# Optimization experiments

Measured on AMD Instinct MI355X. Metric: run time of the kernel, lower is better.

## Reference

```python
"""Hybrid decoder layer stack (Hymba-style parallel head groups).

Each layer:
  1. mixer sub-layer: h = x + W_out[ concat(yA, yB) ] on RMSNorm(x), where one combined
     input projection feeds two parallel head groups:
       A: short gated convolution  yA = B * conv3(C * v) * silu(gA)
       B: Griffin RG-LRU branch   yB = RGLRU(conv4(xb)) * silu(gB)
  2. memory cross-attention sub-layer: h = h + XAttn(RMSNorm(h), RMSNorm(mem)), 4 heads.
A final RMSNorm is applied after the stack.

Inputs:  x (BATCH, SEQ, D_MODEL), mem (BATCH, 256, D_MODEL), per-layer parameters stacked on a
leading DEPTH axis.
Output:  (BATCH, SEQ, D_MODEL).
"""
import jax, jax.numpy as jnp
from jax import lax
import numpy as np

D_MODEL = 2048
BATCH = 1
SEQ = 8192
DEPTH = 1

N_MEM = 256
WIDTH_A = D_MODEL
WIDTH_B = D_MODEL
MIX_WIDTH = WIDTH_A + WIDTH_B
HEAD_DIM = 128
N_HEADS_B = WIDTH_B // HEAD_DIM
CONV_WIDTH_A = 3
CONV_WIDTH_B = 4
LRU_C = 8.0
XATTN_HEADS = 4
XATTN_HEAD_DIM = D_MODEL // XATTN_HEADS
IN_COLS = 4 * WIDTH_A + 2 * WIDTH_B
RMS_EPS = 1e-6


def rms_norm(x, g):
    xf = x.astype(jnp.float32)
    y = xf * lax.rsqrt(jnp.mean(xf * xf, axis=-1, keepdims=True) + RMS_EPS)
    return (y * g.astype(jnp.float32)).astype(x.dtype)


def causal_depthwise_conv(u, w, b):
    k_width = w.shape[0]
    s = u.shape[1]
    up = jnp.pad(u, ((0, 0), (k_width - 1, 0), (0, 0)))
    y = b
    for k in range(k_width):
        y = y + up[:, k:k + s] * w[k]
    return y


def _lin_rec_combine(c1, c2):
    a1, b1 = c1
    a2, b2 = c2
    return a1 * a2, a2 * b1 + b2


def rg_lru(xc, w_r, b_r, w_i, b_i, lam):
    bsz, s, _ = xc.shape
    xh = xc.reshape(bsz, s, N_HEADS_B, HEAD_DIM)
    r_pre = jnp.einsum('bshi,hij->bshj', xh, w_r).reshape(bsz, s, WIDTH_B) + b_r
    i_pre = jnp.einsum('bshi,hij->bshj', xh, w_i).reshape(bsz, s, WIDTH_B) + b_i
    r = jax.nn.sigmoid(r_pre.astype(jnp.float32))
    i = jax.nn.sigmoid(i_pre.astype(jnp.float32))
    log_a = -LRU_C * r * jax.nn.softplus(-lam.astype(jnp.float32))
    a = jnp.exp(log_a)
    mult = jnp.sqrt(-jnp.expm1(2.0 * log_a))
    mult = mult.at[:, 0].set(1.0)
    u = mult * i * xc.astype(jnp.float32)
    _, h = lax.associative_scan(_lin_rec_combine, (a, u), axis=1)
    return h.astype(xc.dtype)


def memory_cross_attention(hn, mn, w_q, w_kv, w_o):
    bsz, s, _ = hn.shape
    m = mn.shape[1]
    q = (hn @ w_q).reshape(bsz, s, XATTN_HEADS, XATTN_HEAD_DIM)
    kv = mn @ w_kv
    k = kv[..., :D_MODEL].reshape(bsz, m, XATTN_HEADS, XATTN_HEAD_DIM)
    v = kv[..., D_MODEL:].reshape(bsz, m, XATTN_HEADS, XATTN_HEAD_DIM)
    scores = jnp.einsum('bshd,bmhd->bhsm', q, k).astype(jnp.float32) * (XATTN_HEAD_DIM ** -0.5)
    p = jax.nn.softmax(scores, axis=-1).astype(v.dtype)
    o = jnp.einsum('bhsm,bmhd->bshd', p, v).reshape(bsz, s, D_MODEL)
    return o @ w_o


def setup_inputs(seed: int = 0) -> dict:
    key = jax.random.key(seed)
    ks = jax.random.split(key, 24)
    f32 = jnp.float32
    nrm = lambda k, shape, scale: jax.random.normal(k, shape, f32) * scale
    a_base = jax.random.uniform(ks[10], (DEPTH, WIDTH_B), f32, 0.9, 0.999)
    return {
        "x": nrm(ks[0], (BATCH, SEQ, D_MODEL), 1.0),
        "mem": nrm(ks[1], (BATCH, N_MEM, D_MODEL), 1.0),
        "norm_mix_g": 1.0 + nrm(ks[2], (DEPTH, D_MODEL), 0.02),
        "w_in": nrm(ks[3], (DEPTH, D_MODEL, IN_COLS), D_MODEL ** -0.5),
        "conv_a_w": nrm(ks[4], (DEPTH, CONV_WIDTH_A, WIDTH_A), CONV_WIDTH_A ** -0.5),
        "conv_a_b": nrm(ks[5], (DEPTH, WIDTH_A), 0.01),
        "conv_b_w": nrm(ks[6], (DEPTH, CONV_WIDTH_B, WIDTH_B), CONV_WIDTH_B ** -0.5),
        "conv_b_b": nrm(ks[7], (DEPTH, WIDTH_B), 0.01),
        "w_rgate": nrm(ks[8], (DEPTH, N_HEADS_B, HEAD_DIM, HEAD_DIM), HEAD_DIM ** -0.5),
        "b_rgate": nrm(ks[9], (DEPTH, WIDTH_B), 0.01),
        "w_igate": nrm(ks[11], (DEPTH, N_HEADS_B, HEAD_DIM, HEAD_DIM), HEAD_DIM ** -0.5),
        "b_igate": nrm(ks[12], (DEPTH, WIDTH_B), 0.01),
        "lru_lambda": jnp.log(a_base) - jnp.log1p(-a_base),
        "w_out": nrm(ks[13], (DEPTH, MIX_WIDTH, D_MODEL), MIX_WIDTH ** -0.5),
        "norm_x_g": 1.0 + nrm(ks[14], (DEPTH, D_MODEL), 0.02),
        "norm_mem_g": 1.0 + nrm(ks[15], (DEPTH, D_MODEL), 0.02),
        "w_q": nrm(ks[16], (DEPTH, D_MODEL, D_MODEL), D_MODEL ** -0.5),
        "w_kv": nrm(ks[17], (DEPTH, D_MODEL, 2 * D_MODEL), D_MODEL ** -0.5),
        "w_o": nrm(ks[18], (DEPTH, D_MODEL, D_MODEL), D_MODEL ** -0.5),
        "norm_f_g": 1.0 + nrm(ks[19], (D_MODEL,), 0.02),
    }


def reference(x, mem, norm_mix_g, w_in, conv_a_w, conv_a_b, conv_b_w, conv_b_b,
              w_rgate, b_rgate, w_igate, b_igate, lru_lambda, w_out,
              norm_x_g, norm_mem_g, w_q, w_kv, w_o, norm_f_g):
    h = x
    for l in range(DEPTH):
        hn = rms_norm(h, norm_mix_g[l])
        proj = hn @ w_in[l]
        v_a, b_a, c_a, g_a, x_b, g_b = jnp.split(
            proj, np.cumsum([WIDTH_A] * 4 + [WIDTH_B])[:].tolist(), axis=-1)
        y_a = b_a * causal_depthwise_conv(c_a * v_a, conv_a_w[l], conv_a_b[l])
        y_a = y_a * jax.nn.silu(g_a)
        x_c = causal_depthwise_conv(x_b, conv_b_w[l], conv_b_b[l])
        y_b = rg_lru(x_c, w_rgate[l], b_rgate[l], w_igate[l], b_igate[l], lru_lambda[l])
        y_b = y_b * jax.nn.silu(g_b)
        h = h + jnp.concatenate([y_a, y_b], axis=-1) @ w_out[l]
        h = h + memory_cross_attention(rms_norm(h, norm_x_g[l]), rms_norm(mem, norm_mem_g[l]),
                                       w_q[l], w_kv[l], w_o[l])
    return rms_norm(h, norm_f_g)
```

## Files before the change

### kernel.hip

```cpp
#include <hip/hip_runtime.h>
#include <hip/hip_cooperative_groups.h>
#include <cstdio>
#include <cstdint>
namespace cg = cooperative_groups;

#define PHASE_PLAN {{0, 10}}

namespace pg8 {
#define PG8_LAS __attribute__((address_space(3)))
typedef unsigned short bf16_t;
typedef short bf16x8 __attribute__((ext_vector_type(8)));
typedef float f32x4 __attribute__((ext_vector_type(4)));
typedef unsigned u32x4 __attribute__((ext_vector_type(4)));
constexpr int BM = 256, BK = 64, HALF = 128, HTB = HALF * BK * 2, STAGE_BYTES = 8 * HTB, NXCD = 8, WGM = 8;

__host__ __device__ __forceinline__ int lds_byte(int r, int c) { const int st = (r >> 4) * 2 + (c >> 5), rr = r & 15, cc = c & 31, ob = rr * 64 + cc * 2; return st * 1024 + (ob ^ (((ob >> 9) & 1) << 5)); }
__host__ __device__ __forceinline__ void stage_rc(int b, int& R, int& C) { const int st = b / 1024, sb = b % 1024, swz = sb ^ (((sb >> 9) & 1) << 5); R = (st >> 1) * 16 + swz / 64; C = (st & 1) * 32 + (swz % 64) / 2; }
__host__ __device__ __forceinline__ int perm32(int rho) { const int n = rho >> 4, i = rho & 15; return 8 * (i >> 2) + 4 * n + (i & 3); }

struct Unit { int pm, pn; };
struct Gemm { int lda, ldb, K; };

__device__ __forceinline__ unsigned cvt_pk_bf16(float lo, float hi) { unsigned r; asm volatile("v_cvt_pk_bf16_f32 %0, %1, %2" : "=v"(r) : "v"(lo), "v"(hi)); return r; }

struct SchedStd {
    const char* A; const char* B; size_t strideA, strideB;
    int nM, nN, nwg, G, c;
    __device__ __forceinline__ void init(const void* A_, int lda, const void* B_, int ldb, int M, int N, int G_, int c_) {
        A = (const char*)A_; B = (const char*)B_; strideA = (size_t)BM * lda * 2; strideB = (size_t)BM * ldb * 2; nM = M / BM; nN = N / BM; nwg = nM * nN; G = G_; c = c_; }
    __device__ __forceinline__ bool next(int i, Unit& u) const {
        const long L = (long)i * G + c; if (L >= nwg) return false;
        int wgid = (int)L; { const int q = nwg / NXCD, r = nwg % NXCD, xcd = wgid % NXCD, off = wgid / NXCD; wgid = (xcd < r ? xcd * (q + 1) : r * (q + 1) + (xcd - r) * q) + off; }
        const int nig = WGM * nN, gid = wgid / nig, fm = gid * WGM, gsz = (nM - fm) < WGM ? (nM - fm) : WGM;
        u.pm = fm + ((wgid % nig) % gsz); u.pn = (wgid % nig) / gsz; return true;
    }
    __device__ __forceinline__ const char* a_base(const Unit& u) const { return A + (size_t)u.pm * strideA; }
    __device__ __forceinline__ const char* b_base(const Unit& u) const { return B + (size_t)u.pn * strideB; }
};

template <class Epi, class Sched, bool ALIGN_EPI>
__device__ __forceinline__ void gemm_phase(PG8_LAS unsigned char* lds, const Gemm g, const Sched& S, const Epi& E) {
    const int tid = threadIdx.x, wid = __builtin_amdgcn_readfirstlane(tid >> 6), lane = tid & 63, wr = wid >> 2, wc = wid & 3, fr = lane & 15, fq = lane >> 4;
    const int K = g.K, nt = K / BK;
    unsigned voffA[2], voffB[2];
#pragma unroll
    for (int i = 0; i < 2; ++i) { int R, C; stage_rc(tid * 16 + i * 8192, R, C); const int Rb = Epi::PERM ? ((R & ~31) + perm32(R & 31)) : R;
        voffA[i] = (unsigned)(R * g.lda + C) * 2u; voffB[i] = (unsigned)(Rb * g.ldb + C) * 2u; }
    const size_t kstep = (size_t)(BK * 2);
    const size_t hA = (size_t)HALF * g.lda * 2, hB = (size_t)HALF * g.ldb * 2;
    const unsigned ldsw = (unsigned)wid * 1024u;
    const int aoff = lds_byte(wr * 64 + fr, fq * 8), boff = lds_byte(wc * 32 + fr, fq * 8);
#define PG8_SA(b, h) (((b) * 2 + (h)) * HTB)
#define PG8_SB(b, h) ((4 + (b) * 2 + (h)) * HTB)
#define PG8_STAGE(bufoff, gbase, voff) do { _Pragma("unroll") for (int _i = 0; _i < 2; ++_i) \
        __builtin_amdgcn_global_load_lds((const unsigned*)((const char*)(gbase) + (voff)[_i]), (PG8_LAS unsigned*)(lds + (bufoff) + ldsw + _i * 8192), 16, 0, 0); } while (0)
#define PG8_LDA(dst, b, h) do { _Pragma("unroll") for (int m = 0; m < 4; ++m) _Pragma("unroll") for (int k = 0; k < 2; ++k) dst[m][k] = *(const PG8_LAS bf16x8*)(lds + PG8_SA(b, h) + aoff + m * 2048 + k * 1024); } while (0)
#define PG8_LDB(dst, b, h) do { _Pragma("unroll") for (int n = 0; n < 2; ++n) _Pragma("unroll") for (int k = 0; k < 2; ++k) dst[n][k] = *(const PG8_LAS bf16x8*)(lds + PG8_SB(b, h) + boff + n * 2048 + k * 1024); } while (0)
#define PG8_MMA(ai, bj, At, Bt) do { __builtin_amdgcn_s_setprio(1); _Pragma("unroll") for (int m = 0; m < 4; ++m) _Pragma("unroll") for (int n = 0; n < 2; ++n) _Pragma("unroll") for (int k = 0; k < 2; ++k) \
        acc[ai][bj][m][n] = __builtin_amdgcn_mfma_f32_16x16x32_bf16(Bt[n][k], At[m][k], acc[ai][bj][m][n], 0, 0, 0); __builtin_amdgcn_s_setprio(0); } while (0)
#define PG8_WAIT_V(n) asm volatile("s_waitcnt vmcnt(" #n ")" ::: "memory")
#define PG8_WAIT_L(n) asm volatile("s_waitcnt lgkmcnt(" #n ")" ::: "memory")
#define PG8_BAR __builtin_amdgcn_s_barrier()
#define PG8_SCHED __builtin_amdgcn_sched_barrier(0)
    Unit cur, nxt; int ui = 0;
    if (!S.next(0, cur)) return;
    f32x4 acc[2][2][4][2];
#pragma unroll
    for (int a = 0; a < 2; ++a)
#pragma unroll
        for (int b = 0; b < 2; ++b)
#pragma unroll
            for (int m = 0; m < 4; ++m)
#pragma unroll
                for (int n = 0; n < 2; ++n) acc[a][b][m][n] = (f32x4){0.f, 0.f, 0.f, 0.f};
    bf16x8 At[4][2], B0[2][2], B1[2][2];
    const char* cA = S.a_base(cur); const char* cB = S.b_base(cur);
    PG8_STAGE(PG8_SB(0, 0), cB, voffB); PG8_STAGE(PG8_SB(0, 1), cB + hB, voffB); PG8_STAGE(PG8_SA(0, 0), cA, voffA); PG8_STAGE(PG8_SA(0, 1), cA + hA, voffA);
    if (wr == 1) PG8_BAR;
    PG8_WAIT_V(2); PG8_BAR;
    PG8_STAGE(PG8_SB(1, 0), cB + kstep, voffB); PG8_STAGE(PG8_SA(1, 0), cA + kstep, voffA); PG8_STAGE(PG8_SB(1, 1), cB + hB + kstep, voffB);
    PG8_WAIT_V(6); PG8_BAR;
    for (;;) {
        const bool has_next = S.next(ui + 1, nxt);
        const char* nA = has_next ? S.a_base(nxt) : cA; const char* nB = has_next ? S.b_base(nxt) : cB;
        for (int t = 0; t < nt; t += 2) {
            const bool last = (t == nt - 2);
            const char* a1 = cA + (size_t)(t + 1) * kstep;
            const char* a2 = last ? nA : cA + (size_t)(t + 2) * kstep; const char* b2 = last ? nB : cB + (size_t)(t + 2) * kstep;
            const char* a3 = a2 + kstep; const char* b3 = b2 + kstep;
            PG8_LDB(B0, 0, 0); PG8_LDB(B1, 0, 1); PG8_SCHED; PG8_LDA(At, 0, 0); PG8_STAGE(PG8_SA(1, 1), a1 + hA, voffA);
            PG8_WAIT_V(8); PG8_WAIT_L(0); PG8_BAR; PG8_MMA(0, 0, At, B0); PG8_MMA(0, 1, At, B1); PG8_BAR; PG8_SCHED;
            PG8_LDA(At, 0, 1); PG8_STAGE(PG8_SB(0, 0), b2, voffB); PG8_STAGE(PG8_SB(0, 1), b2 + hB, voffB); PG8_STAGE(PG8_SA(0, 0), a2, voffA);
            PG8_WAIT_V(8); PG8_WAIT_L(0); PG8_BAR; PG8_MMA(1, 0, At, B0); PG8_MMA(1, 1, At, B1); PG8_BAR; PG8_SCHED;
            PG8_LDB(B0, 1, 0); PG8_LDB(B1, 1, 1); PG8_SCHED; PG8_LDA(At, 1, 0); PG8_STAGE(PG8_SA(0, 1), a2 + hA, voffA);
            PG8_WAIT_V(8); PG8_WAIT_L(0); PG8_BAR; PG8_MMA(0, 0, At, B0); PG8_MMA(0, 1, At, B1); PG8_BAR; PG8_SCHED;
            PG8_LDA(At, 1, 1); PG8_STAGE(PG8_SB(1, 0), b3, voffB); PG8_STAGE(PG8_SB(1, 1), b3 + hB, voffB); PG8_STAGE(PG8_SA(1, 0), a3, voffA);
            PG8_WAIT_V(8); PG8_WAIT_L(0); PG8_BAR; PG8_MMA(1, 0, At, B0); PG8_MMA(1, 1, At, B1); PG8_BAR; PG8_SCHED;
        }
        if constexpr (ALIGN_EPI) { if (wr == 0) PG8_BAR; }
        if constexpr (!Epi::AFTER_DRAIN) { E(acc, cur, wr, wc, fr, fq); }
        if (!has_next) break;
#pragma unroll
        for (int a = 0; a < 2; ++a)
#pragma unroll
            for (int b = 0; b < 2; ++b)
#pragma unroll
                for (int m = 0; m < 4; ++m)
#pragma unroll
                    for (int n = 0; n < 2; ++n) acc[a][b][m][n] = (f32x4){0.f, 0.f, 0.f, 0.f};
        cur = nxt; cA = nA; cB = nB; ++ui;
        if constexpr (ALIGN_EPI) { if (wr == 1) PG8_BAR; }
    }
    PG8_WAIT_V(0);
    if constexpr (!ALIGN_EPI) { if (wr == 0) PG8_BAR; }
    PG8_BAR;
    if constexpr (Epi::AFTER_DRAIN) { E.fused(acc, cur, wr, wc, fr, fq, lds, wid, lane); }
#undef PG8_SA
#undef PG8_SB
#undef PG8_STAGE
#undef PG8_LDA
#undef PG8_LDB
#undef PG8_MMA
#undef PG8_WAIT_V
#undef PG8_WAIT_L
#undef PG8_BAR
#undef PG8_SCHED
}
}

constexpr int NWAVES = 8;
constexpr int SEQ = 8192, DM = 2048, NMEM = 256, INC = 12288, MIXW = 4096, NHB = 16, HD = 128, XH = 4, XHD = 512;
constexpr float RMS_EPS = 1e-6f;
constexpr int N_PHASES = 10;

constexpr size_t MiB = 1u << 20;
constexpr size_t WS_ROWSS = 0;
constexpr size_t WS_BAR = 65536;
constexpr size_t CTL_ZERO_BYTES = 131072;
constexpr size_t WS_WG = 1 * MiB;
constexpr size_t WS_MN = 2 * MiB;
constexpr size_t WS_KB = 3 * MiB;
constexpr size_t WS_VT = 4 * MiB;
constexpr size_t WS_AGG = 5 * MiB;
constexpr size_t WS_LP = 7 * MiB;
constexpr size_t WS_WOUT = 8 * MiB;
constexpr size_t WS_WQ = 24 * MiB;
constexpr size_t WS_WO = 32 * MiB;
constexpr size_t WS_WIN = 40 * MiB;
constexpr size_t WS_WKV = 88 * MiB;
constexpr size_t WS_XN = 104 * MiB;
constexpr size_t WS_YCAT = 40 * MiB;
constexpr size_t WS_PROJ = 136 * MiB;
constexpr size_t WS_H1B = 136 * MiB;
constexpr size_t WS_Q = 168 * MiB;
constexpr size_t WS_P = 200 * MiB;
constexpr size_t WS_O = 216 * MiB;
constexpr size_t WS_END = 328 * MiB;

constexpr int RING_BYTES = 131072;
constexpr int LDS_BYTES = 147456;

#define GAS __attribute__((address_space(1)))
#define LAS __attribute__((address_space(3)))
typedef unsigned short bf16;
typedef unsigned v4u __attribute__((ext_vector_type(4)));
typedef unsigned v2u __attribute__((ext_vector_type(2)));
typedef float f32x4 __attribute__((ext_vector_type(4)));
typedef float f32x2 __attribute__((ext_vector_type(2)));
typedef short bf16x8 __attribute__((ext_vector_type(8)));
#define LDS_WAIT() asm volatile("s_waitcnt lgkmcnt(0)" ::: "memory")

__device__ __forceinline__ unsigned pk2(float lo, float hi) { return pg8::cvt_pk_bf16(lo, hi); }
__device__ __forceinline__ float bflo(unsigned v) { return __builtin_bit_cast(float, v << 16); }
__device__ __forceinline__ float bfhi(unsigned v) { return __builtin_bit_cast(float, v & 0xffff0000u); }
__device__ __forceinline__ float wave_sum(float v) {
#pragma unroll
    for (int o = 1; o < 64; o <<= 1) v += __shfl_xor(v, o);
    return v;
}
__device__ __forceinline__ float sigmoidf_(float x) { return __builtin_amdgcn_rcpf(1.0f + __builtin_amdgcn_exp2f(-1.4426950408889634f * x)); }


#define XB_TMO      128
#define XB_XCNT(j)  (256  + 64 * (j))
#define XB_XSUB(j)  (1280 + 64 * (j))
#define XB_XGEN(j)  (2304 + 64 * (j))
#define XB_TOP      3328
#define XB_TOPGEN   3392
#define XCD_BAR_WORDS 3456
#define XB_SPIN_CAP (1u << 18)
__device__ __forceinline__ unsigned xb_ld(unsigned* p)              { return __hip_atomic_load(p, __ATOMIC_RELAXED, __HIP_MEMORY_SCOPE_AGENT); }
__device__ __forceinline__ unsigned xb_add(unsigned* p, unsigned v) { return __hip_atomic_fetch_add(p, v, __ATOMIC_RELAXED, __HIP_MEMORY_SCOPE_AGENT); }
__device__ __forceinline__ unsigned xb_xcc_id() { return (unsigned)__builtin_amdgcn_s_getreg((3 << 11) | 20) & 0xFu; }
#define XB_SPIN(cond, bar) do { unsigned _sp = 0; while (cond) { __builtin_amdgcn_s_sleep(1); \
    if ((++_sp & 255u) == 0u) { if (xb_ld(&(bar)[XB_TMO])) break; if (_sp > XB_SPIN_CAP) { atomicAdd(&(bar)[XB_TMO], 1u); break; } } } } while (0)
struct XcdBarrier { unsigned* bar; unsigned x; volatile LAS unsigned* st; };
__device__ __forceinline__ XcdBarrier xcd_barrier_post(unsigned* bar, volatile LAS unsigned* st) {
    XcdBarrier b; b.bar = bar; b.x = xb_xcc_id(); b.st = st;
    if (threadIdx.x == 0) (void)xb_add(&bar[XB_XCNT(b.x)], 1u);
    return b;
}
__device__ __forceinline__ void xcd_barrier_complete(unsigned* bar, unsigned x, unsigned& nloc, unsigned& nx) {
    const unsigned G = gridDim.x * gridDim.y * gridDim.z;
    unsigned sum, cnt, mine, sp = 0u;
    for (;;) {
        sum = 0u; cnt = 0u; mine = 0u;
#pragma unroll
        for (unsigned j = 0; j < 16; ++j) { const unsigned c = xb_ld(&bar[XB_XCNT(j)]); sum += c; cnt += (c > 0u) ? 1u : 0u; mine = (j == x) ? c : mine; }
        if (sum == G) break;
        __builtin_amdgcn_s_sleep(1);
        if ((++sp & 255u) == 0u) { if (xb_ld(&bar[XB_TMO])) break; if (sp > XB_SPIN_CAP) { atomicAdd(&bar[XB_TMO], 1u); break; } }
    }
    nloc = mine > 0u ? mine : 1u; nx = cnt > 0u ? cnt : 1u;
}
__device__ __forceinline__ void xcd_barrier(const XcdBarrier& b) {
    asm volatile("s_waitcnt vmcnt(0)" ::: "memory");
    __syncthreads();
    if (threadIdx.x == 0) {
        unsigned* bar = b.bar;
        __builtin_amdgcn_s_waitcnt(0);
        unsigned nloc = b.st[0], nx = b.st[1];
        if (nloc == 0u) { xcd_barrier_complete(bar, b.x, nloc, nx); b.st[0] = nloc; b.st[1] = nx; }
        const unsigned old = xb_add(&bar[XB_XSUB(b.x)], 1u);
        const unsigned gen = old / nloc;
        if (old + 1u == (gen + 1u) * nloc) {
            __builtin_amdgcn_fence(__ATOMIC_RELEASE, "agent");
            asm volatile("s_waitcnt vmcnt(0)" ::: "memory");
            const unsigned og = xb_add(&bar[XB_TOP], 1u);
            const unsigned tg = og / nx;
            if (og + 1u == (tg + 1u) * nx) xb_add(&bar[XB_TOPGEN], 1u);
            else XB_SPIN(xb_ld(&bar[XB_TOPGEN]) == tg, bar);
            __builtin_amdgcn_fence(__ATOMIC_ACQUIRE, "agent");
            xb_add(&bar[XB_XGEN(b.x)], 1u);
            asm volatile("s_waitcnt vmcnt(0)" ::: "memory");
        } else {
            XB_SPIN(xb_ld(&bar[XB_XGEN(b.x)]) == gen, bar);
            __builtin_amdgcn_fence(__ATOMIC_ACQUIRE, "agent");
            asm volatile("s_waitcnt vmcnt(0)" ::: "memory");
        }
    }
    __syncthreads();
}

struct Args {
    const float* in[20]; float* out; unsigned char* ws; int ph_lo, ph_hi, li, pad;
};

struct Frame {
    LAS unsigned char* lds;
    int tid, lane, wave, vcu, G;
    const float *x, *mem, *g_mix, *w_in, *caw, *cab, *cbw, *cbb, *w_r, *b_r, *w_i, *b_i, *lam, *w_out, *g_x, *g_mem, *w_q, *w_kv, *w_o, *g_f;
    float* out; unsigned char* ws;
};

namespace pg8 {
__device__ __forceinline__ void store_tile_bf16(const f32x4 (&acc)[2][2][4][2], bf16_t* tile, int ldc, int wr, int wc, int fr, int fq) {
#pragma unroll
    for (int ai = 0; ai < 2; ++ai)
#pragma unroll
        for (int m = 0; m < 4; ++m) { bf16_t* rowp = tile + (size_t)(ai * HALF + wr * 64 + m * 16 + fr) * ldc + wc * 32 + 8 * fq;
#pragma unroll
            for (int bj = 0; bj < 2; ++bj) { const f32x4 v0 = acc[ai][bj][m][0], v1 = acc[ai][bj][m][1];
                u32x4 w; w.x = cvt_pk_bf16(v0[0], v0[1]); w.y = cvt_pk_bf16(v0[2], v0[3]); w.z = cvt_pk_bf16(v1[0], v1[1]); w.w = cvt_pk_bf16(v1[2], v1[3]);
                *(u32x4*)(rowp + bj * HALF) = w; } }
}
struct EpiProj {
    static constexpr bool PERM = true, AFTER_DRAIN = false;
    bf16_t* O; int ldc;
    __device__ __forceinline__ void operator()(const f32x4 (&acc)[2][2][4][2], const Unit& u, int wr, int wc, int fr, int fq) const {
        store_tile_bf16(acc, O + (size_t)u.pm * BM * ldc + (size_t)u.pn * BM, ldc, wr, wc, fr, fq); }
};
struct SchedKV {
    const char* mn; const char* wkv; int G, c;
    __device__ __forceinline__ bool next(int i, Unit& u) const { const int L = i * G + c; if (L >= 16) return false; u.pm = L; u.pn = 0; return true; }
    __device__ __forceinline__ const char* a_base(const Unit& u) const { return u.pm < 8 ? mn : wkv + (size_t)(2048 + (u.pm - 8) * 256) * 2048 * 2; }
    __device__ __forceinline__ const char* b_base(const Unit& u) const { return u.pm < 8 ? wkv + (size_t)(u.pm * 256) * 2048 * 2 : mn; }
};
struct EpiKV {
    static constexpr bool PERM = true, AFTER_DRAIN = false;
    bf16_t* Kb; bf16_t* Vt;
    __device__ __forceinline__ void operator()(const f32x4 (&acc)[2][2][4][2], const Unit& u, int wr, int wc, int fr, int fq) const {
        if (u.pm < 8) store_tile_bf16(acc, Kb + (size_t)u.pm * BM, 2048, wr, wc, fr, fq);
        else store_tile_bf16(acc, Vt + (size_t)(u.pm - 8) * BM * 256, 256, wr, wc, fr, fq); }
};
struct EpiRes1 {
    static constexpr bool PERM = true, AFTER_DRAIN = false;
    const float* x; float* h1; bf16_t* h1b; float* rowss;
    __device__ __forceinline__ void operator()(const f32x4 (&acc)[2][2][4][2], const Unit& u, int wr, int wc, int fr, int fq) const {
#pragma unroll
        for (int ai = 0; ai < 2; ++ai)
#pragma unroll
            for (int m = 0; m < 4; ++m) { const int row = u.pm * BM + ai * HALF + wr * 64 + m * 16 + fr; float ss = 0.f;
#pragma unroll
                for (int bj = 0; bj < 2; ++bj) { const size_t off = (size_t)row * DM + u.pn * BM + bj * HALF + wc * 32 + 8 * fq;
                    const f32x4 v0 = *(const f32x4*)(x + off) + acc[ai][bj][m][0], v1 = *(const f32x4*)(x + off + 4) + acc[ai][bj][m][1];
                    *(f32x4*)(h1 + off) = v0; *(f32x4*)(h1 + off + 4) = v1;
                    ss += (v0[0] * v0[0] + v0[1] * v0[1]) + (v0[2] * v0[2] + v0[3] * v0[3]) + (v1[0] * v1[0] + v1[1] * v1[1]) + (v1[2] * v1[2] + v1[3] * v1[3]);
                    u32x4 w; w.x = cvt_pk_bf16(v0[0], v0[1]); w.y = cvt_pk_bf16(v0[2], v0[3]); w.z = cvt_pk_bf16(v1[0], v1[1]); w.w = cvt_pk_bf16(v1[2], v1[3]);
                    *(u32x4*)(h1b + off) = w; }
                ss += __shfl_xor(ss, 16); ss += __shfl_xor(ss, 32);
                if (fq == 0) atomicAdd(rowss + row, ss); }
    }
};
struct EpiQ {
    static constexpr bool PERM = true, AFTER_DRAIN = false;
    bf16_t* Q; const float* rowss; float c;
    __device__ __forceinline__ void operator()(const f32x4 (&acc)[2][2][4][2], const Unit& u, int wr, int wc, int fr, int fq) const {
#pragma unroll
        for (int ai = 0; ai < 2; ++ai)
#pragma unroll
            for (int m = 0; m < 4; ++m) { const int row = u.pm * BM + ai * HALF + wr * 64 + m * 16 + fr;
                const float rs = c / sqrtf(rowss[row] * (1.0f / DM) + RMS_EPS);
#pragma unroll
                for (int bj = 0; bj < 2; ++bj) { const size_t off = (size_t)row * DM + u.pn * BM + bj * HALF + wc * 32 + 8 * fq;
                    const f32x4 v0 = acc[ai][bj][m][0] * rs, v1 = acc[ai][bj][m][1] * rs;
                    u32x4 w; w.x = cvt_pk_bf16(v0[0], v0[1]); w.y = cvt_pk_bf16(v0[2], v0[3]); w.z = cvt_pk_bf16(v1[0], v1[1]); w.w = cvt_pk_bf16(v1[2], v1[3]);
                    *(u32x4*)(Q + off) = w; } }
    }
};
struct SchedS {
    const char* q; const char* kb; int G, c;
    __device__ __forceinline__ bool next(int i, Unit& u) const { const int L = i * G + c; if (L >= 128) return false; u.pm = L >> 2; u.pn = L & 3; return true; }
    __device__ __forceinline__ const char* a_base(const Unit& u) const { return q + ((size_t)u.pm * BM * DM + (size_t)u.pn * XHD) * 2; }
    __device__ __forceinline__ const char* b_base(const Unit& u) const { return kb + (size_t)u.pn * XHD * 2; }
};
struct EpiSoftmax {
    static constexpr bool PERM = true, AFTER_DRAIN = true;
    bf16_t* P; float* lpart;
    __device__ __forceinline__ void fused(const f32x4 (&acc)[2][2][4][2], const Unit& u, int wr, int wc, int fr, int fq, PG8_LAS unsigned char* lds, int wid, int lane) const {
        PG8_LAS float* Pm = (PG8_LAS float*)lds;
#pragma unroll
        for (int ai = 0; ai < 2; ++ai)
#pragma unroll
            for (int m = 0; m < 4; ++m) { float mx = -3.0e38f;
#pragma unroll
                for (int bj = 0; bj < 2; ++bj)
#pragma unroll
                    for (int n = 0; n < 2; ++n) { const f32x4 v = acc[ai][bj][m][n]; mx = fmaxf(mx, fmaxf(fmaxf(v[0], v[1]), fmaxf(v[2], v[3]))); }
                mx = fmaxf(mx, __shfl_xor(mx, 16)); mx = fmaxf(mx, __shfl_xor(mx, 32));
                if (fq == 0) Pm[(ai * HALF + wr * 64 + m * 16 + fr) * 4 + wc] = mx; }
        asm volatile("s_waitcnt lgkmcnt(0)" ::: "memory"); __builtin_amdgcn_s_barrier(); asm volatile("" ::: "memory");
#pragma unroll
        for (int ai = 0; ai < 2; ++ai)
#pragma unroll
            for (int m = 0; m < 4; ++m) { const int r = ai * HALF + wr * 64 + m * 16 + fr; const int row = u.pm * BM + r;
                const f32x4 pm4 = *(const PG8_LAS f32x4*)(Pm + r * 4); const float mx = fmaxf(fmaxf(pm4[0], pm4[1]), fmaxf(pm4[2], pm4[3]));
                float l = 0.f;
#pragma unroll
                for (int bj = 0; bj < 2; ++bj) { f32x4 v0 = acc[ai][bj][m][0], v1 = acc[ai][bj][m][1];
#pragma unroll
                    for (int e = 0; e < 4; ++e) { v0[e] = __builtin_amdgcn_exp2f(v0[e] - mx); v1[e] = __builtin_amdgcn_exp2f(v1[e] - mx); }
                    l += (v0[0] + v0[1]) + (v0[2] + v0[3]) + (v1[0] + v1[1]) + (v1[2] + v1[3]);
                    u32x4 w; w.x = cvt_pk_bf16(v0[0], v0[1]); w.y = cvt_pk_bf16(v0[2], v0[3]); w.z = cvt_pk_bf16(v1[0], v1[1]); w.w = cvt_pk_bf16(v1[2], v1[3]);
                    *(u32x4*)(P + (size_t)row * 1024 + u.pn * 256 + bj * HALF + wc * 32 + 8 * fq) = w; }
                l += __shfl_xor(l, 16); l += __shfl_xor(l, 32);
                if (fq == 0) lpart[(size_t)row * 16 + u.pn * 4 + wc] = l; }
    }
};
struct SchedO {
    const char* p; const char* vt; int G, c;
    __device__ __forceinline__ bool next(int i, Unit& u) const { const int L = i * G + c; if (L >= 256) return false; u.pm = L >> 3; u.pn = L & 7; return true; }
    __device__ __forceinline__ const char* a_base(const Unit& u) const { return p + ((size_t)u.pm * BM * 1024 + (size_t)(u.pn >> 1) * 256) * 2; }
    __device__ __forceinline__ const char* b_base(const Unit& u) const { return vt + (size_t)u.pn * BM * 256 * 2; }
};
struct EpiO {
    static constexpr bool PERM = true, AFTER_DRAIN = false;
    bf16_t* O; const float* lpart;
    __device__ __forceinline__ void operator()(const f32x4 (&acc)[2][2][4][2], const Unit& u, int wr, int wc, int fr, int fq) const {
#pragma unroll
        for (int ai = 0; ai < 2; ++ai)
#pragma unroll
            for (int m = 0; m < 4; ++m) { const int row = u.pm * BM + ai * HALF + wr * 64 + m * 16 + fr;
                const f32x4 lp = *(const f32x4*)(lpart + (size_t)row * 16 + (u.pn >> 1) * 4); const float inv = 1.0f / ((lp[0] + lp[1]) + (lp[2] + lp[3]));
#pragma unroll
                for (int bj = 0; bj < 2; ++bj) { const size_t off = (size_t)row * DM + u.pn * BM + bj * HALF + wc * 32 + 8 * fq;
                    const f32x4 v0 = acc[ai][bj][m][0] * inv, v1 = acc[ai][bj][m][1] * inv;
                    u32x4 w; w.x = cvt_pk_bf16(v0[0], v0[1]); w.y = cvt_pk_bf16(v0[2], v0[3]); w.z = cvt_pk_bf16(v1[0], v1[1]); w.w = cvt_pk_bf16(v1[2], v1[3]);
                    *(u32x4*)(O + off) = w; } }
    }
};
struct EpiRes2 {
    static constexpr bool PERM = true, AFTER_DRAIN = false;
    float* out;
    __device__ __forceinline__ void operator()(const f32x4 (&acc)[2][2][4][2], const Unit& u, int wr, int wc, int fr, int fq) const {
#pragma unroll
        for (int ai = 0; ai < 2; ++ai)
#pragma unroll
            for (int m = 0; m < 4; ++m) { const int row = u.pm * BM + ai * HALF + wr * 64 + m * 16 + fr;
#pragma unroll
                for (int bj = 0; bj < 2; ++bj) { const size_t off = (size_t)row * DM + u.pn * BM + bj * HALF + wc * 32 + 8 * fq;
                    const f32x4 v0 = *(const f32x4*)(out + off) + acc[ai][bj][m][0], v1 = *(const f32x4*)(out + off + 4) + acc[ai][bj][m][1];
                    *(f32x4*)(out + off) = v0; *(f32x4*)(out + off + 4) = v1; } }
    }
};
}

__device__ __forceinline__ void p0_transpose_item(const float* W, int K, int N, bf16* WT, int row_off, const float* g, LAS float* scr, int item, int lane) {
    const int nblk = N / 32, kb = item / nblk, nb = item % nblk, k0 = 64 * kb, n0 = 32 * nb;
#pragma unroll 8
    for (int i = 0; i < 32; ++i) { const int kk = 2 * i + (lane >> 5); float v = W[(size_t)(k0 + kk) * N + n0 + (lane & 31)]; if (g) v *= g[k0 + kk]; scr[kk * 33 + (lane & 31)] = v; }
    LDS_WAIT(); asm volatile("" ::: "memory");
    const int c = lane & 7;
#pragma unroll
    for (int j = 0; j < 4; ++j) { const int n = (lane >> 3) + 8 * j; const LAS float* s = scr + (8 * c) * 33 + n;
        v4u o; o.x = pk2(s[0 * 33], s[1 * 33]); o.y = pk2(s[2 * 33], s[3 * 33]); o.z = pk2(s[4 * 33], s[5 * 33]); o.w = pk2(s[6 * 33], s[7 * 33]);
        *(v4u*)(WT + (size_t)(row_off + n0 + n) * K + k0 + 8 * c) = o; }
    LDS_WAIT(); asm volatile("" ::: "memory");
}
__device__ __forceinline__ void rms_row_to_bf16(const float* xrow, const float* g, bf16* orow, int lane) {
    const f32x4* xr = (const f32x4*)xrow + lane; const f32x4* gr = (const f32x4*)g + lane;
    f32x4 v[8]; float s = 0.f;
#pragma unroll
    for (int j = 0; j < 8; ++j) { v[j] = xr[64 * j]; s += (v[j][0] * v[j][0] + v[j][1] * v[j][1]) + (v[j][2] * v[j][2] + v[j][3] * v[j][3]); }
    const float rstd = 1.0f / sqrtf(wave_sum(s) * (1.0f / DM) + RMS_EPS);
    v2u* o8 = (v2u*)orow + lane;
#pragma unroll
    for (int j = 0; j < 8; ++j) { const f32x4 gg = gr[64 * j]; v2u o; o.x = pk2(v[j][0] * rstd * gg[0], v[j][1] * rstd * gg[1]); o.y = pk2(v[j][2] * rstd * gg[2], v[j][3] * rstd * gg[3]); o8[64 * j] = o; }
}
__device__ __forceinline__ void p0_prologue(Frame& F) {
    LAS float* scr = (LAS float*)(F.lds + F.wave * 16384);
    const int gw = F.vcu * NWAVES + F.wave, NGW = F.G * NWAVES;
    bf16* Win_t = (bf16*)(F.ws + WS_WIN); bf16* Wout_t = (bf16*)(F.ws + WS_WOUT); bf16* Wq_t = (bf16*)(F.ws + WS_WQ); bf16* Wkv_t = (bf16*)(F.ws + WS_WKV); bf16* Wo_t = (bf16*)(F.ws + WS_WO); bf16* Wg_t = (bf16*)(F.ws + WS_WG);
    constexpr int I_IN = (DM / 64) * (INC / 32), I_OUT = (MIXW / 64) * (DM / 32), I_Q = (DM / 64) * (DM / 32), I_KV = (DM / 64) * (2 * DM / 32), I_O = I_Q, I_G = 2 * NHB * 8;
    constexpr int NITEMS = I_IN + I_OUT + I_Q + I_KV + I_O + I_G;
    for (int m = gw; m < SEQ; m += NGW) rms_row_to_bf16(F.x + (size_t)m * DM, F.g_mix, (bf16*)(F.ws + WS_XN) + (size_t)m * DM, F.lane);
    for (int m = gw; m < NMEM; m += NGW) rms_row_to_bf16(F.mem + (size_t)m * DM, F.g_mem, (bf16*)(F.ws + WS_MN) + (size_t)m * DM, F.lane);
    for (int it = gw; it < NITEMS; it += NGW) {
        int r = it;
        if (r < I_IN) { p0_transpose_item(F.w_in, DM, INC, Win_t, 0, nullptr, scr, r, F.lane); continue; } r -= I_IN;
        if (r < I_OUT) { p0_transpose_item(F.w_out, MIXW, DM, Wout_t, 0, nullptr, scr, r, F.lane); continue; } r -= I_OUT;
        if (r < I_Q) { p0_transpose_item(F.w_q, DM, DM, Wq_t, 0, F.g_x, scr, r, F.lane); continue; } r -= I_Q;
        if (r < I_KV) { p0_transpose_item(F.w_kv, DM, 2 * DM, Wkv_t, 0, nullptr, scr, r, F.lane); continue; } r -= I_KV;
        if (r < I_O) { p0_transpose_item(F.w_o, DM, DM, Wo_t, 0, nullptr, scr, r, F.lane); continue; } r -= I_O;
        { const int gate = r / (NHB * 8), hh = (r / 8) % NHB, sub = r % 8;
          p0_transpose_item((gate ? F.w_i : F.w_r) + (size_t)hh * HD * HD, HD, HD, Wg_t + (size_t)hh * 256 * HD, gate * HD, nullptr, scr, sub, F.lane); }
    }
    float* rowss = (float*)(F.ws + WS_ROWSS);
    for (int i = F.vcu * NWAVES * 64 + F.tid; i < SEQ; i += F.G * NWAVES * 64) rowss[i] = 0.f;
}

__device__ __forceinline__ void conva_unit(Frame& F, int cidx) {
    const bf16* proj = (const bf16*)(F.ws + WS_PROJ); bf16* ycat = (bf16*)(F.ws + WS_YCAT);
    const int chb = (F.tid & 255) * 8, tstart = cidx * 32 + (F.tid >> 8) * 16;
    f32x4 w0[2], w1[2], w2[2], bb[2], cm2[2], cm1[2];
#pragma unroll
    for (int e = 0; e < 2; ++e) { w0[e] = *(const f32x4*)(F.caw + chb + 4 * e); w1[e] = *(const f32x4*)(F.caw + DM + chb + 4 * e); w2[e] = *(const f32x4*)(F.caw + 2 * DM + chb + 4 * e); bb[e] = *(const f32x4*)(F.cab + chb + 4 * e);
        cm2[e] = (f32x4){0.f, 0.f, 0.f, 0.f}; cm1[e] = cm2[e]; }
#pragma unroll
    for (int k = 0; k < 2; ++k) { const int tt = tstart - 2 + k;
        if (tt >= 0) { const v4u v = *(const v4u*)(proj + (size_t)tt * INC + chb), c = *(const v4u*)(proj + (size_t)tt * INC + 2 * DM + chb);
            f32x4 c0 = (f32x4){bflo(c.x) * bflo(v.x), bfhi(c.x) * bfhi(v.x), bflo(c.y) * bflo(v.y), bfhi(c.y) * bfhi(v.y)};
            f32x4 c1 = (f32x4){bflo(c.z) * bflo(v.z), bfhi(c.z) * bfhi(v.z), bflo(c.w) * bflo(v.w), bfhi(c.w) * bfhi(v.w)};
            if (k == 0) { cm2[0] = c0; cm2[1] = c1; } else { cm1[0] = c0; cm1[1] = c1; } } }
#pragma unroll 4
    for (int r = 0; r < 16; ++r) { const size_t ro = (size_t)(tstart + r) * INC + chb;
        const v4u v = *(const v4u*)(proj + ro), b = *(const v4u*)(proj + ro + DM), c = *(const v4u*)(proj + ro + 2 * DM), g = *(const v4u*)(proj + ro + 3 * DM);
        const f32x4 c0 = (f32x4){bflo(c.x) * bflo(v.x), bfhi(c.x) * bfhi(v.x), bflo(c.y) * bflo(v.y), bfhi(c.y) * bfhi(v.y)};
        const f32x4 c1 = (f32x4){bflo(c.z) * bflo(v.z), bfhi(c.z) * bfhi(v.z), bflo(c.w) * bflo(v.w), bfhi(c.w) * bfhi(v.w)};
        const f32x4 cv0 = bb[0] + w0[0] * cm2[0] + w1[0] * cm1[0] + w2[0] * c0, cv1 = bb[1] + w0[1] * cm2[1] + w1[1] * cm1[1] + w2[1] * c1;
        const f32x4 g0 = (f32x4){bflo(g.x), bfhi(g.x), bflo(g.y), bfhi(g.y)}, g1 = (f32x4){bflo(g.z), bfhi(g.z), bflo(g.w), bfhi(g.w)};
        const f32x4 b0 = (f32x4){bflo(b.x), bfhi(b.x), bflo(b.y), bfhi(b.y)}, b1 = (f32x4){bflo(b.z), bfhi(b.z), bflo(b.w), bfhi(b.w)};
        f32x4 y0, y1;
#pragma unroll
        for (int e = 0; e < 4; ++e) { y0[e] = b0[e] * cv0[e] * g0[e] * sigmoidf_(g0[e]); y1[e] = b1[e] * cv1[e] * g1[e] * sigmoidf_(g1[e]); }
        v4u o; o.x = pk2(y0[0], y0[1]); o.y = pk2(y0[2], y0[3]); o.z = pk2(y1[0], y1[1]); o.w = pk2(y1[2], y1[3]);
        *(v4u*)(ycat + (size_t)(tstart + r) * MIXW + chb) = o;
        cm2[0] = cm1[0]; cm2[1] = cm1[1]; cm1[0] = c0; cm1[1] = c1; }
}

constexpr int SC_RAW = 0, SC_RAWS = 272, SC_XB = 18432, SC_XBS = 272, SC_XF = 35840, SC_XFS = 528, SC_GT = 69632, SC_GTS = 272, SC_GTB = 17408;
constexpr int NGRP = SEQ / 512;
__device__ __forceinline__ float fast_sigmoid(float x) { return __builtin_amdgcn_rcpf(1.0f + __builtin_amdgcn_exp2f(-1.4426950408889634f * x)); }
template <int PASS>
__device__ __forceinline__ void scan_super(Frame& F, int g, int h) {
    LAS unsigned char* L = F.lds;
    const bf16* proj = (const bf16*)(F.ws + WS_PROJ);
    const int tid = F.tid, lane = F.lane, w = F.wave, fr = lane & 15, fq = lane >> 4;
    const int chl = w * 16 + fr, ch = h * HD + chl;
    const int cg8 = tid & 15, r0 = tid >> 4, chb = h * HD + cg8 * 8;
    f32x4 wk[4][2], bb[2];
#pragma unroll
    for (int k = 0; k < 4; ++k) { wk[k][0] = *(const f32x4*)(F.cbw + k * DM + chb); wk[k][1] = *(const f32x4*)(F.cbw + k * DM + chb + 4); }
    bb[0] = *(const f32x4*)(F.cbb + chb); bb[1] = *(const f32x4*)(F.cbb + chb + 4);
    const bf16* wg = (const bf16*)(F.ws + WS_WG) + ((size_t)(h * 256 + chl)) * HD + fq * 8;
    bf16x8 br[4], bi[4];
#pragma unroll
    for (int ks = 0; ks < 4; ++ks) { br[ks] = *(const bf16x8*)(wg + ks * 32); bi[ks] = *(const bf16x8*)(wg + HD * HD + ks * 32); }
    const float brg = F.b_r[ch], big = F.b_i[ch], c8l = -8.0f * 1.4426950408889634f * log1pf(expf(-F.lam[ch]));
    float hcar = 0.f, Pacc = 1.f;
    if (PASS == 1) { const f32x2* ag = (const f32x2*)(F.ws + WS_AGG) + ch;
        for (int gg = 0; gg < g; ++gg) { const f32x2 v = ag[(size_t)gg * DM]; hcar = v[0] * hcar + v[1]; } }
    v4u pr[3], pg[2];
#define SC_LOADTILE(T0) do { _Pragma("unroll") for (int i_ = 0; i_ < 3; ++i_) { const int p_ = tid + i_ * 512, tt_ = (T0) - 3 + (p_ >> 4); pr[i_] = (v4u){0u, 0u, 0u, 0u}; \
        if (p_ < 1072 && tt_ >= 0) pr[i_] = *(const v4u*)(proj + (size_t)tt_ * INC + 4 * DM + h * HD + (p_ & 15) * 8); } \
        if (PASS == 1) { _Pragma("unroll") for (int i_ = 0; i_ < 2; ++i_) { const int p_ = tid + i_ * 512; pg[i_] = *(const v4u*)(proj + (size_t)((T0) + (p_ >> 4)) * INC + 5 * DM + h * HD + (p_ & 15) * 8); } } } while (0)
    SC_LOADTILE(g * 512);
    for (int cc = 0; cc < 8; ++cc) {
        const int t0 = g * 512 + cc * 64; const int gtb = SC_GT + (cc & 1) * SC_GTB;
#pragma unroll
        for (int i = 0; i < 3; ++i) { const int p = tid + i * 512; if (p < 1072) *(LAS v4u*)(L + SC_RAW + (p >> 4) * SC_RAWS + (p & 15) * 16) = pr[i]; }
        if (PASS == 1) {
#pragma unroll
            for (int i = 0; i < 2; ++i) { const int p = tid + i * 512; *(LAS v4u*)(L + gtb + (p >> 4) * SC_GTS + (p & 15) * 16) = pg[i]; } }
        __syncthreads();
        if (cc < 7) SC_LOADTILE(t0 + 64);
#pragma unroll
        for (int it = 0; it < 2; ++it) { const int r = r0 + it * 32;
            f32x4 a0 = bb[0], a1 = bb[1];
#pragma unroll
            for (int k = 0; k < 4; ++k) { const v4u v = *(const LAS v4u*)(L + SC_RAW + (r + k) * SC_RAWS + cg8 * 16);
                a0 += wk[k][0] * (f32x4){bflo(v.x), bfhi(v.x), bflo(v.y), bfhi(v.y)}; a1 += wk[k][1] * (f32x4){bflo(v.z), bfhi(v.z), bflo(v.w), bfhi(v.w)}; }
            v4u o; o.x = pk2(a0[0], a0[1]); o.y = pk2(a0[2], a0[3]); o.z = pk2(a1[0], a1[1]); o.w = pk2(a1[2], a1[3]);
            *(LAS v4u*)(L + SC_XB + r * SC_XBS + cg8 * 16) = o;
            *(LAS f32x4*)(L + SC_XF + r * SC_XFS + cg8 * 32) = a0; *(LAS f32x4*)(L + SC_XF + r * SC_XFS + cg8 * 32 + 16) = a1; }
        __syncthreads();
        f32x4 ar[4], ai[4];
#pragma unroll
        for (int rb = 0; rb < 4; ++rb) { ar[rb] = (f32x4){0.f, 0.f, 0.f, 0.f}; ai[rb] = ar[rb];
#pragma unroll
            for (int ks = 0; ks < 4; ++ks) { const bf16x8 a = *(const LAS bf16x8*)(L + SC_XB + (rb * 16 + fr) * SC_XBS + (ks * 32 + fq * 8) * 2);
                ar[rb] = __builtin_amdgcn_mfma_f32_16x16x32_bf16(a, br[ks], ar[rb], 0, 0, 0); ai[rb] = __builtin_amdgcn_mfma_f32_16x16x32_bf16(a, bi[ks], ai[rb], 0, 0, 0); } }
        f32x4 Pv[4], Hv[4];
#pragma unroll
        for (int rb = 0; rb < 4; ++rb) { float Pc = 1.f, Hc = 0.f;
#pragma unroll
            for (int idx = 0; idx < 4; ++idx) { const int tl = rb * 16 + fq * 4 + idx;
                const float xc = *(const LAS float*)(L + SC_XF + tl * SC_XFS + chl * 4);
                const float r = fast_sigmoid(ar[rb][idx] + brg), ig = fast_sigmoid(ai[rb][idx] + big);
                const float a = __builtin_amdgcn_exp2f(c8l * r); float mult = __builtin_amdgcn_sqrtf(fmaxf(1.0f - a * a, 0.f)); if (t0 + tl == 0) mult = 1.0f;
                const float uu = mult * ig * xc;
                Hc = a * Hc + uu; Pc *= a; Pv[rb][idx] = Pc; Hv[rb][idx] = Hc; } }
#pragma unroll
        for (int rb = 0; rb < 4; ++rb) {
            float Pt = Pv[rb][3], Ht = Hv[rb][3];
            float Pp = __shfl_up(Pt, 16), Hp = __shfl_up(Ht, 16); if (fq >= 1) { Ht = Pt * Hp + Ht; Pt = Pt * Pp; }
            Pp = __shfl_up(Pt, 32); Hp = __shfl_up(Ht, 32); if (fq >= 2) { Ht = Pt * Hp + Ht; Pt = Pt * Pp; }
            float Pe = __shfl_up(Pt, 16), He = __shfl_up(Ht, 16); if (fq == 0) { Pe = 1.f; He = 0.f; }
            const float Ptot = __shfl(Pt, fr + 48), Htot = __shfl(Ht, fr + 48);
            if (PASS == 1) { const float hent = Pe * hcar + He;
#pragma unroll
                for (int idx = 0; idx < 4; ++idx) { const int tl = rb * 16 + fq * 4 + idx; const float hv = Pv[rb][idx] * hent + Hv[rb][idx];
                    LAS unsigned short* gp = (LAS unsigned short*)(L + gtb + tl * SC_GTS + chl * 2);
                    const float gg = __builtin_bit_cast(float, (unsigned)(*gp) << 16); const float y = hv * gg * fast_sigmoid(gg);
                    *gp = (unsigned short)(pk2(y, 0.f) & 0xffffu); } }
            hcar = Ptot * hcar + Htot; Pacc *= Ptot;
        }
        if (PASS == 1) { __syncthreads();
            bf16* ycat = (bf16*)(F.ws + WS_YCAT);
#pragma unroll
            for (int it = 0; it < 2; ++it) { const int r = r0 + it * 32;
                *(v4u*)(ycat + (size_t)(t0 + r) * MIXW + DM + h * HD + cg8 * 8) = *(const LAS v4u*)(L + gtb + r * SC_GTS + cg8 * 16); } }
    }
#undef SC_LOADTILE
    if (PASS == 0) { if (fq == 0) *((f32x2*)(F.ws + WS_AGG) + (size_t)g * DM + ch) = (f32x2){Pacc, hcar}; }
    __syncthreads();
}

__device__ __forceinline__ void final_norm_row(float* row, const float* g, int lane) {
    f32x4* xr = (f32x4*)row + lane; const f32x4* gr = (const f32x4*)g + lane;
    f32x4 v[8]; float s = 0.f;
#pragma unroll
    for (int j = 0; j < 8; ++j) { v[j] = xr[64 * j]; s += (v[j][0] * v[j][0] + v[j][1] * v[j][1]) + (v[j][2] * v[j][2] + v[j][3] * v[j][3]); }
    const float rstd = 1.0f / sqrtf(wave_sum(s) * (1.0f / DM) + RMS_EPS);
#pragma unroll
    for (int j = 0; j < 8; ++j) xr[64 * j] = v[j] * rstd * gr[64 * j];
}

__global__ void __launch_bounds__(NWAVES * 64, 2) hymba_fwd(Args args) {
    extern __shared__ __attribute__((aligned(16))) unsigned char lds[];
    cg::grid_group grid = cg::this_grid();
    Frame F;
    F.lds = (LAS unsigned char*)lds;
    F.tid = threadIdx.x; F.lane = F.tid & 63; F.wave = __builtin_amdgcn_readfirstlane(F.tid >> 6);
    F.G = gridDim.x; { const int bx = blockIdx.x; F.vcu = (F.G % 8 == 0) ? (bx % 8) * (F.G / 8) + bx / 8 : bx; }
    F.x = args.in[0]; F.mem = args.in[1]; F.g_mix = args.in[2]; F.w_in = args.in[3]; F.caw = args.in[4]; F.cab = args.in[5]; F.cbw = args.in[6]; F.cbb = args.in[7];
    F.w_r = args.in[8]; F.b_r = args.in[9]; F.w_i = args.in[10]; F.b_i = args.in[11]; F.lam = args.in[12]; F.w_out = args.in[13]; F.g_x = args.in[14]; F.g_mem = args.in[15];
    F.w_q = args.in[16]; F.w_kv = args.in[17]; F.w_o = args.in[18]; F.g_f = args.in[19]; F.out = args.out; F.ws = args.ws;
    unsigned char* ws = args.ws;
    const int lo = args.ph_lo, hi = args.ph_hi;
    volatile LAS unsigned* MISC = (volatile LAS unsigned*)(F.lds + RING_BYTES + 64);
    if (F.tid < 2) MISC[F.tid] = 0u;
    __syncthreads();
    XcdBarrier bar = xcd_barrier_post((unsigned*)(ws + WS_BAR) + args.li * XCD_BAR_WORDS, MISC);
    if (lo < 0) grid.sync();
#define IN(k) (lo <= (k) && (k) < hi)
#define SEAM(k) do { if (IN(k) && IN((k) + 1)) xcd_barrier(bar); } while (0)

    if (IN(0)) { p0_prologue(F); }
    SEAM(0);
    if (IN(1)) {
        { pg8::Gemm g{DM, DM, DM}; pg8::SchedStd S; S.init(ws + WS_XN, DM, ws + WS_WIN, DM, SEQ, INC, F.G, (int)blockIdx.x);
          pg8::EpiProj E{(pg8::bf16_t*)(ws + WS_PROJ), INC};
          pg8::gemm_phase<pg8::EpiProj, pg8::SchedStd, true>(F.lds, g, S, E); }
        { pg8::Gemm g{DM, DM, DM}; pg8::SchedKV S{(const char*)(ws + WS_MN), (const char*)(ws + WS_WKV), F.G, (int)blockIdx.x};
          pg8::EpiKV E{(pg8::bf16_t*)(ws + WS_KB), (pg8::bf16_t*)(ws + WS_VT)};
          pg8::gemm_phase<pg8::EpiKV, pg8::SchedKV, true>(F.lds, g, S, E); }
    }
    SEAM(1);
    if (IN(2)) {
        for (int u = F.vcu; u < SEQ / 32; u += F.G) conva_unit(F, u);
        for (int u = F.vcu; u < NGRP * NHB; u += F.G) scan_super<0>(F, u >> 4, u & 15);
    }
    SEAM(2);
    if (IN(3)) {
        for (int u = F.vcu; u < NGRP * NHB; u += F.G) scan_super<1>(F, u >> 4, u & 15);
    }
    SEAM(3);
    if (IN(4)) {
        pg8::Gemm g{MIXW, MIXW, MIXW}; pg8::SchedStd S; S.init(ws + WS_YCAT, MIXW, ws + WS_WOUT, MIXW, SEQ, DM, F.G, (int)blockIdx.x);
        pg8::EpiRes1 E{F.x, F.out, (pg8::bf16_t*)(ws + WS_H1B), (float*)(ws + WS_ROWSS)};
        pg8::gemm_phase<pg8::EpiRes1, pg8::SchedStd, true>(F.lds, g, S, E);
    }
    SEAM(4);
    if (IN(5)) {
        pg8::Gemm g{DM, DM, DM}; pg8::SchedStd S; S.init(ws + WS_H1B, DM, ws + WS_WQ, DM, SEQ, DM, F.G, (int)blockIdx.x);
        pg8::EpiQ E{(pg8::bf16_t*)(ws + WS_Q), (const float*)(ws + WS_ROWSS), 0.04419417382415922f * 1.4426950408889634f};
        pg8::gemm_phase<pg8::EpiQ, pg8::SchedStd, true>(F.lds, g, S, E);
    }
    SEAM(5);
    if (IN(6)) {
        pg8::Gemm g{DM, DM, XHD}; pg8::SchedS S{(const char*)(ws + WS_Q), (const char*)(ws + WS_KB), F.G, (int)blockIdx.x};
        pg8::EpiSoftmax E{(pg8::bf16_t*)(ws + WS_P), (float*)(ws + WS_LP)};
        pg8::gemm_phase<pg8::EpiSoftmax, pg8::SchedS, false>(F.lds, g, S, E);
    }
    SEAM(6);
    if (IN(7)) {
        pg8::Gemm g{1024, 256, 256}; pg8::SchedO S{(const char*)(ws + WS_P), (const char*)(ws + WS_VT), F.G, (int)blockIdx.x};
        pg8::EpiO E{(pg8::bf16_t*)(ws + WS_O), (const float*)(ws + WS_LP)};
        pg8::gemm_phase<pg8::EpiO, pg8::SchedO, true>(F.lds, g, S, E);
    }
    SEAM(7);
    if (IN(8)) {
        pg8::Gemm g{DM, DM, DM}; pg8::SchedStd S; S.init(ws + WS_O, DM, ws + WS_WO, DM, SEQ, DM, F.G, (int)blockIdx.x);
        pg8::EpiRes2 E{F.out};
        pg8::gemm_phase<pg8::EpiRes2, pg8::SchedStd, true>(F.lds, g, S, E);
    }
    SEAM(8);
    if (IN(9)) {
        const int gw = F.vcu * NWAVES + F.wave, NGW = F.G * NWAVES;
        for (int m = gw; m < SEQ; m += NGW) final_norm_row(F.out + (size_t)m * DM, F.g_f, F.lane);
    }
#undef IN
#undef SEAM
}

extern "C" void kernel_launch(void* const* d_in, const int* in_sizes, int n_in, void* d_out, int out_size, void* d_ws, size_t ws_size, hipStream_t stream) {
    static int grid = 0;
    if (grid == 0) {
        if (n_in != 20 || out_size != SEQ * DM || ws_size < WS_END) { fprintf(stderr, "kernel_launch: unexpected shapes (n_in %d out %d ws %zu)\n", n_in, out_size, ws_size); grid = -1; return; }
        int dev = 0, cus = 0, per_cu = 0;
        if (hipGetDevice(&dev) != hipSuccess || hipDeviceGetAttribute(&cus, hipDeviceAttributeMultiprocessorCount, dev) != hipSuccess) { grid = -1; return; }
        if (hipFuncSetAttribute((const void*)hymba_fwd, hipFuncAttributeMaxDynamicSharedMemorySize, LDS_BYTES) != hipSuccess) { fprintf(stderr, "kernel_launch: hipFuncSetAttribute failed\n"); grid = -1; return; }
        if (hipOccupancyMaxActiveBlocksPerMultiprocessor(&per_cu, (const void*)hymba_fwd, NWAVES * 64, LDS_BYTES) != hipSuccess || per_cu < 1) { fprintf(stderr, "kernel_launch: occupancy query says %d\n", per_cu); }
        (void)hipGetLastError();
        grid = cus;
    }
    if (grid < 0) return;
    if (hipMemsetAsync((char*)d_ws, 0, CTL_ZERO_BYTES, stream) != hipSuccess) { fprintf(stderr, "kernel_launch: memset failed\n"); return; }
    Args a{};
    for (int i = 0; i < 20; ++i) a.in[i] = (const float*)d_in[i];
    a.out = (float*)d_out; a.ws = (unsigned char*)d_ws;
    static const int plan[][2] = PHASE_PLAN;
    for (int li = 0; li < (int)(sizeof(plan) / sizeof(plan[0])); ++li) {
        a.ph_lo = plan[li][0]; a.ph_hi = plan[li][1]; a.li = li;
        void* kargs[] = {&a};
        hipError_t e = hipLaunchCooperativeKernel((const void*)hymba_fwd, dim3(grid), dim3(NWAVES * 64), kargs, LDS_BYTES, stream);
        if (e != hipSuccess) { fprintf(stderr, "kernel_launch: cooperative launch %d failed: %s\n", li, hipGetErrorString(e)); break; }
    }
}
```

Baseline: 963.8 us.

## Overlap memory KV GEMM with weight-transpose prologue on dedicated workgroups

Splits the prologue so the memory RMSNorm and W_kv transpose run first, followed by a grid barrier. Then 16 workgroups compute the K/V projection GEMM while the other 240 finish the remaining weight transposes and input normalization. The KV GEMM no longer runs as a serial step after the big projection GEMM. This adds an extra barrier and a rank remap that depends on blockIdx/vcu ordering, and the prologue work is now spread over fewer workgroups.

```diff
diff --git a/kernel.hip b/kernel.hip
--- a/kernel.hip
+++ b/kernel.hip
@@ -417,26 +417,31 @@
 #pragma unroll
     for (int j = 0; j < 8; ++j) { const f32x4 gg = gr[64 * j]; v2u o; o.x = pk2(v[j][0] * rstd * gg[0], v[j][1] * rstd * gg[1]); o.y = pk2(v[j][2] * rstd * gg[2], v[j][3] * rstd * gg[3]); o8[64 * j] = o; }
 }
-__device__ __forceinline__ void p0_prologue(Frame& F) {
+__device__ __forceinline__ void p0a_prologue(Frame& F) {
     LAS float* scr = (LAS float*)(F.lds + F.wave * 16384);
     const int gw = F.vcu * NWAVES + F.wave, NGW = F.G * NWAVES;
-    bf16* Win_t = (bf16*)(F.ws + WS_WIN); bf16* Wout_t = (bf16*)(F.ws + WS_WOUT); bf16* Wq_t = (bf16*)(F.ws + WS_WQ); bf16* Wkv_t = (bf16*)(F.ws + WS_WKV); bf16* Wo_t = (bf16*)(F.ws + WS_WO); bf16* Wg_t = (bf16*)(F.ws + WS_WG);
-    constexpr int I_IN = (DM / 64) * (INC / 32), I_OUT = (MIXW / 64) * (DM / 32), I_Q = (DM / 64) * (DM / 32), I_KV = (DM / 64) * (2 * DM / 32), I_O = I_Q, I_G = 2 * NHB * 8;
-    constexpr int NITEMS = I_IN + I_OUT + I_Q + I_KV + I_O + I_G;
+    bf16* Wkv_t = (bf16*)(F.ws + WS_WKV);
+    constexpr int I_KV = (DM / 64) * (2 * DM / 32);
+    for (int m = gw; m < NMEM; m += NGW) rms_row_to_bf16(F.mem + (size_t)m * DM, F.g_mem, (bf16*)(F.ws + WS_MN) + (size_t)m * DM, F.lane);
+    for (int it = gw; it < I_KV; it += NGW) p0_transpose_item(F.w_kv, DM, 2 * DM, Wkv_t, 0, nullptr, scr, it, F.lane);
+    float* rowss = (float*)(F.ws + WS_ROWSS);
+    for (int i = F.vcu * NWAVES * 64 + F.tid; i < SEQ; i += F.G * NWAVES * 64) rowss[i] = 0.f;
+}
+__device__ __forceinline__ void p0b_prologue(Frame& F, int gw, int NGW) {
+    LAS float* scr = (LAS float*)(F.lds + F.wave * 16384);
+    bf16* Win_t = (bf16*)(F.ws + WS_WIN); bf16* Wout_t = (bf16*)(F.ws + WS_WOUT); bf16* Wq_t = (bf16*)(F.ws + WS_WQ); bf16* Wo_t = (bf16*)(F.ws + WS_WO); bf16* Wg_t = (bf16*)(F.ws + WS_WG);
+    constexpr int I_IN = (DM / 64) * (INC / 32), I_OUT = (MIXW / 64) * (DM / 32), I_Q = (DM / 64) * (DM / 32), I_O = I_Q, I_G = 2 * NHB * 8;
+    constexpr int NITEMS = I_IN + I_OUT + I_Q + I_O + I_G;
     for (int m = gw; m < SEQ; m += NGW) rms_row_to_bf16(F.x + (size_t)m * DM, F.g_mix, (bf16*)(F.ws + WS_XN) + (size_t)m * DM, F.lane);
-    for (int m = gw; m < NMEM; m += NGW) rms_row_to_bf16(F.mem + (size_t)m * DM, F.g_mem, (bf16*)(F.ws + WS_MN) + (size_t)m * DM, F.lane);
     for (int it = gw; it < NITEMS; it += NGW) {
         int r = it;
         if (r < I_IN) { p0_transpose_item(F.w_in, DM, INC, Win_t, 0, nullptr, scr, r, F.lane); continue; } r -= I_IN;
         if (r < I_OUT) { p0_transpose_item(F.w_out, MIXW, DM, Wout_t, 0, nullptr, scr, r, F.lane); continue; } r -= I_OUT;
         if (r < I_Q) { p0_transpose_item(F.w_q, DM, DM, Wq_t, 0, F.g_x, scr, r, F.lane); continue; } r -= I_Q;
-        if (r < I_KV) { p0_transpose_item(F.w_kv, DM, 2 * DM, Wkv_t, 0, nullptr, scr, r, F.lane); continue; } r -= I_KV;
         if (r < I_O) { p0_transpose_item(F.w_o, DM, DM, Wo_t, 0, nullptr, scr, r, F.lane); continue; } r -= I_O;
         { const int gate = r / (NHB * 8), hh = (r / 8) % NHB, sub = r % 8;
           p0_transpose_item((gate ? F.w_i : F.w_r) + (size_t)hh * HD * HD, HD, HD, Wg_t + (size_t)hh * 256 * HD, gate * HD, nullptr, scr, sub, F.lane); }
     }
-    float* rowss = (float*)(F.ws + WS_ROWSS);
-    for (int i = F.vcu * NWAVES * 64 + F.tid; i < SEQ; i += F.G * NWAVES * 64) rowss[i] = 0.f;
 }
 
 __device__ __forceinline__ void conva_unit(Frame& F, int cidx) {
@@ -586,13 +591,27 @@
 #define IN(k) (lo <= (k) && (k) < hi)
 #define SEAM(k) do { if (IN(k) && IN((k) + 1)) xcd_barrier(bar); } while (0)
 
-    if (IN(0)) { p0_prologue(F); }
+    if (IN(0)) {
+        p0a_prologue(F);
+        xcd_barrier(bar);
+        const bool kvwg = (F.G == 256) && (blockIdx.x < 16);
+        if (kvwg) {
+            pg8::Gemm g{DM, DM, DM}; pg8::SchedKV S{(const char*)(ws + WS_MN), (const char*)(ws + WS_WKV), F.G, (int)blockIdx.x};
+            pg8::EpiKV E{(pg8::bf16_t*)(ws + WS_KB), (pg8::bf16_t*)(ws + WS_VT)};
+            pg8::gemm_phase<pg8::EpiKV, pg8::SchedKV, true>(F.lds, g, S, E);
+        } else if (F.G == 256) {
+            const int rank = (F.vcu >> 5) * 30 + (F.vcu & 31) - 2;
+            p0b_prologue(F, rank * NWAVES + F.wave, 240 * NWAVES);
+        } else {
+            p0b_prologue(F, F.vcu * NWAVES + F.wave, F.G * NWAVES);
+        }
+    }
     SEAM(0);
     if (IN(1)) {
         { pg8::Gemm g{DM, DM, DM}; pg8::SchedStd S; S.init(ws + WS_XN, DM, ws + WS_WIN, DM, SEQ, INC, F.G, (int)blockIdx.x);
           pg8::EpiProj E{(pg8::bf16_t*)(ws + WS_PROJ), INC};
           pg8::gemm_phase<pg8::EpiProj, pg8::SchedStd, true>(F.lds, g, S, E); }
-        { pg8::Gemm g{DM, DM, DM}; pg8::SchedKV S{(const char*)(ws + WS_MN), (const char*)(ws + WS_WKV), F.G, (int)blockIdx.x};
+        if (F.G != 256) { pg8::Gemm g{DM, DM, DM}; pg8::SchedKV S{(const char*)(ws + WS_MN), (const char*)(ws + WS_WKV), F.G, (int)blockIdx.x};
           pg8::EpiKV E{(pg8::bf16_t*)(ws + WS_KB), (pg8::bf16_t*)(ws + WS_VT)};
           pg8::gemm_phase<pg8::EpiKV, pg8::SchedKV, true>(F.lds, g, S, E); }
     }
```

After: 930.2 us. -3.5%, faster.
